# Kernel optimization log

Hardware: AMD Instinct MI355X
Metric: run time of the kernel (lower is better)

The kernel has to match this reference:

```python
import jax
import jax.numpy as jnp
from jax import lax
import numpy as np

D_MODEL = 1024
BATCH = 8
SEQ = 8192
DEPTH = 1
DEC_BATCH = 32
DEC_SEQ = 32
PAST_LEN = 4096

CHUNK = 64
N_META = 16
Q_BLOCK = 128
EPS = 1e-6
NEG_INF = -1e30
MLA_HEADS = 8
MLA_Q_LORA = 384
MLA_KV_LORA = 256
MLA_NOPE = 64
MLA_ROPE = 32
MLA_QK_DIM = MLA_NOPE + MLA_ROPE
MLA_V = 64
MLA_WIDTH = MLA_HEADS * MLA_V
MLA_SCALE = MLA_QK_DIM ** -0.5
ROPE_THETA = 10000.0
FOX_HEADS = 8
FOX_HEAD_DIM = 64
FOX_WIDTH = FOX_HEADS * FOX_HEAD_DIM
FOX_SCALE = FOX_HEAD_DIM ** -0.5
FORGET_BIAS_INIT = 3.0
D_MIX = MLA_WIDTH + FOX_WIDTH
IN_SPLIT_SIZES = (MLA_Q_LORA, MLA_KV_LORA, MLA_ROPE, FOX_WIDTH, FOX_WIDTH, FOX_WIDTH, FOX_HEADS)
D_IN = sum(IN_SPLIT_SIZES)
IN_SPLIT_POINTS = tuple(int(v) for v in np.cumsum(IN_SPLIT_SIZES)[:-1])
D_FF = ((8 * D_MODEL + 3 * 256 - 1) // (3 * 256)) * 256


def rms_norm(x, g):
    xf = x.astype(jnp.float32)
    y = xf * lax.rsqrt(jnp.mean(xf * xf, axis=-1, keepdims=True) + EPS)
    return (y * g.astype(jnp.float32)).astype(x.dtype)


def rope(x, pos):
    half = MLA_ROPE // 2
    inv_freq = ROPE_THETA ** (-jnp.arange(half, dtype=jnp.float32) / half)
    ang = pos.astype(jnp.float32)[:, None] * inv_freq[None, :]
    cos = jnp.cos(ang)[None, :, None, :]
    sin = jnp.sin(ang)[None, :, None, :]
    xf = x.astype(jnp.float32)
    x1, x2 = xf[..., :half], xf[..., half:]
    return jnp.concatenate([x1 * cos - x2 * sin, x2 * cos + x1 * sin], axis=-1).astype(x.dtype)


def attend(q, k, v, scale, valid, bias=None):
    s = jnp.einsum('bqhd,bkhd->bhqk', q, k).astype(jnp.float32) * scale
    if bias is not None:
        s = s + bias
    if valid is not None:
        s = jnp.where(valid, s, NEG_INF)
    p = jax.nn.softmax(s, axis=-1).astype(v.dtype)
    return jnp.einsum('bhqk,bkhd->bqhd', p, v)


def fox_bias(cum_q, cum_k):
    return jnp.transpose(cum_q, (0, 2, 1))[..., :, None] - jnp.transpose(cum_k, (0, 2, 1))[..., None, :]


def project(h, pos, w_in, b_forget, q_norm, w_uq, kv_norm):
    B, L, _ = h.shape
    proj = h @ w_in
    c_q, c_kv, k_r, f_q, f_k, f_v, f_logit = jnp.split(proj, IN_SPLIT_POINTS, axis=-1)
    q = (rms_norm(c_q, q_norm) @ w_uq).reshape(B, L, MLA_HEADS, MLA_QK_DIM)
    q_mla = jnp.concatenate([q[..., :MLA_NOPE], rope(q[..., MLA_NOPE:], pos)], axis=-1)
    latent = rms_norm(c_kv, kv_norm)
    k_rope = rope(k_r[:, :, None, :], pos)[:, :, 0, :]
    heads = lambda a: a.reshape(B, L, FOX_HEADS, FOX_HEAD_DIM)
    log_f = jax.nn.log_sigmoid(f_logit.astype(jnp.float32) + b_forget.astype(jnp.float32))
    return q_mla, latent, k_rope, heads(f_q), heads(f_k), heads(f_v), log_f


def expand_mla_kv(latent, k_rope, w_ukv):
    B, K, _ = latent.shape
    kv = (latent @ w_ukv).reshape(B, K, MLA_HEADS, MLA_NOPE + MLA_V)
    k = jnp.concatenate([kv[..., :MLA_NOPE],
                         jnp.broadcast_to(k_rope[:, :, None, :], (B, K, MLA_HEADS, MLA_ROPE))], axis=-1)
    return k, kv[..., MLA_NOPE:]


def mix_prompt(h, w_in, b_forget, q_norm, w_uq, kv_norm, w_ukv):
    B, L, _ = h.shape
    idx = jnp.arange(L)
    cid = jnp.where(idx < N_META, -1, (idx - N_META) // CHUNK)
    q_mla, latent, k_rope, f_q, f_k, f_v, log_f = project(h, idx, w_in, b_forget, q_norm, w_uq, kv_norm)
    k_mla, v_mla = expand_mla_kv(latent, k_rope, w_ukv)
    cum = jnp.cumsum(log_f, axis=1)

    def block(start):
        take = lambda a: lax.dynamic_slice_in_dim(a, start, Q_BLOCK, axis=1)
        q_idx = start + jnp.arange(Q_BLOCK)
        q_cid = lax.dynamic_slice_in_dim(cid, start, Q_BLOCK, axis=0)
        o_a = attend(take(q_mla), k_mla, v_mla, MLA_SCALE, cid[None, :] <= q_cid[:, None])
        o_b = attend(take(f_q), f_k, f_v, FOX_SCALE, idx[None, :] <= q_idx[:, None],
                     fox_bias(take(cum), cum))
        return jnp.concatenate([o_a.reshape(B, Q_BLOCK, MLA_WIDTH),
                                o_b.reshape(B, Q_BLOCK, FOX_WIDTH)], axis=-1)

    out = lax.map(block, jnp.arange(0, L, Q_BLOCK))
    mixed = jnp.moveaxis(out, 0, 1).reshape(B, L, D_MIX)
    return mixed, (latent, k_rope, f_k, f_v, log_f)


def mix_sample(h, c_lat, c_kr, c_fk, c_fv, c_lf, w_in, b_forget, q_norm, w_uq, kv_norm, w_ukv):
    B, S, _ = h.shape
    past = c_lat.shape[1]
    pos = past + jnp.arange(S)
    q_mla, latent, k_rope, f_q, f_k, f_v, log_f = project(h, pos, w_in, b_forget, q_norm, w_uq, kv_norm)
    k_mla, v_mla = expand_mla_kv(jnp.concatenate([c_lat, latent], axis=1),
                                 jnp.concatenate([c_kr, k_rope], axis=1), w_ukv)
    o_a = attend(q_mla, k_mla, v_mla, MLA_SCALE, None)
    cum = jnp.cumsum(jnp.concatenate([c_lf.astype(jnp.float32), log_f], axis=1), axis=1)
    valid = jnp.arange(past + S)[None, :] <= pos[:, None]
    o_b = attend(f_q, jnp.concatenate([c_fk, f_k], axis=1), jnp.concatenate([c_fv, f_v], axis=1),
                 FOX_SCALE, valid, fox_bias(cum[:, past:], cum))
    mixed = jnp.concatenate([o_a.reshape(B, S, MLA_WIDTH), o_b.reshape(B, S, FOX_WIDTH)], axis=-1)
    return mixed, (latent, k_rope, f_k, f_v, log_f)


def finish_layer(x, mixed, w_out, norm_ffn, w_gate, w_up, w_down):
    x = x + mixed @ w_out
    h = rms_norm(x, norm_ffn)
    return x + (jax.nn.silu(h @ w_gate) * (h @ w_up)) @ w_down


def setup_inputs(seed: int = 0) -> dict:
    key = jax.random.key(seed)
    ks = jax.random.split(key, 22)
    nrm = lambda k, shape, scale=1.0: scale * jax.random.normal(k, shape, jnp.float32)
    gain = lambda k, shape: 1.0 + 0.02 * jax.random.normal(k, shape, jnp.float32)
    return {
        'x_prompt': nrm(ks[0], (BATCH, SEQ, D_MODEL)),
        'x_sample': nrm(ks[1], (DEC_BATCH, DEC_SEQ, D_MODEL)),
        'cache_mla_latent': nrm(ks[2], (DEPTH, DEC_BATCH, PAST_LEN, MLA_KV_LORA)),
        'cache_mla_krope': nrm(ks[3], (DEPTH, DEC_BATCH, PAST_LEN, MLA_ROPE)),
        'cache_fox_k': nrm(ks[4], (DEPTH, DEC_BATCH, PAST_LEN, FOX_HEADS, FOX_HEAD_DIM)),
        'cache_fox_v': nrm(ks[5], (DEPTH, DEC_BATCH, PAST_LEN, FOX_HEADS, FOX_HEAD_DIM)),
        'cache_fox_logf': jax.nn.log_sigmoid(FORGET_BIAS_INIT + nrm(ks[6], (DEPTH, DEC_BATCH, PAST_LEN, FOX_HEADS))),
        'meta_tokens': nrm(ks[7], (N_META, D_MODEL)),
        'norm_mix': gain(ks[8], (DEPTH, D_MODEL)),
        'w_in': nrm(ks[9], (DEPTH, D_MODEL, D_IN), D_MODEL ** -0.5),
        'b_forget': FORGET_BIAS_INIT + 0.5 * nrm(ks[10], (DEPTH, FOX_HEADS)),
        'mla_q_norm': gain(ks[11], (DEPTH, MLA_Q_LORA)),
        'w_mla_uq': nrm(ks[12], (DEPTH, MLA_Q_LORA, MLA_HEADS * MLA_QK_DIM), MLA_Q_LORA ** -0.5),
        'mla_kv_norm': gain(ks[13], (DEPTH, MLA_KV_LORA)),
        'w_mla_ukv': nrm(ks[14], (DEPTH, MLA_KV_LORA, MLA_HEADS * (MLA_NOPE + MLA_V)), MLA_KV_LORA ** -0.5),
        'w_out': nrm(ks[15], (DEPTH, D_MIX, D_MODEL), D_MIX ** -0.5),
        'norm_ffn': gain(ks[16], (DEPTH, D_MODEL)),
        'w_ffn_gate': nrm(ks[17], (DEPTH, D_MODEL, D_FF), D_MODEL ** -0.5),
        'w_ffn_up': nrm(ks[18], (DEPTH, D_MODEL, D_FF), D_MODEL ** -0.5),
        'w_ffn_down': nrm(ks[19], (DEPTH, D_FF, D_MODEL), D_FF ** -0.5),
        'norm_final': gain(ks[20], (D_MODEL,)),
    }


def reference(x_prompt, x_sample, cache_mla_latent, cache_mla_krope, cache_fox_k, cache_fox_v,
              cache_fox_logf, meta_tokens, norm_mix, w_in, b_forget, mla_q_norm, w_mla_uq,
              mla_kv_norm, w_mla_ukv, w_out, norm_ffn, w_ffn_gate, w_ffn_up, w_ffn_down, norm_final):
    B = x_prompt.shape[0]
    L = N_META + x_prompt.shape[1]
    L_pad = -(-L // Q_BLOCK) * Q_BLOCK
    xp = jnp.concatenate([jnp.broadcast_to(meta_tokens[None].astype(x_prompt.dtype), (B, N_META, D_MODEL)),
                          x_prompt], axis=1)
    xp = jnp.pad(xp, ((0, 0), (0, L_pad - L), (0, 0)))
    xs = x_sample
    prompt_rows = []
    sample_rows = []
    for l in range(DEPTH):
        mix_w = (w_in[l], b_forget[l], mla_q_norm[l], w_mla_uq[l], mla_kv_norm[l], w_mla_ukv[l])
        ffn_w = (w_out[l], norm_ffn[l], w_ffn_gate[l], w_ffn_up[l], w_ffn_down[l])
        mixed, rows = mix_prompt(rms_norm(xp, norm_mix[l]), *mix_w)
        xp = finish_layer(xp, mixed, *ffn_w)
        prompt_rows.append(rows)
        mixed, rows = mix_sample(rms_norm(xs, norm_mix[l]), cache_mla_latent[l], cache_mla_krope[l],
                                 cache_fox_k[l], cache_fox_v[l], cache_fox_logf[l], *mix_w)
        xs = finish_layer(xs, mixed, *ffn_w)
        sample_rows.append(rows)
    y_prompt = rms_norm(xp[:, N_META:L], norm_final)
    y_sample = rms_norm(xs, norm_final)
    lat_p, kr_p, fk_p, fv_p, lf_p = [jnp.stack([r[i][:, :L] for r in prompt_rows]) for i in range(5)]
    lat_s, kr_s, fk_s, fv_s, lf_s = [jnp.stack([r[i] for r in sample_rows]) for i in range(5)]
    return (y_prompt, y_sample, lat_p, kr_p, fk_p, fv_p, lf_p, lat_s, kr_s, fk_s, fv_s, lf_s)
```

## Files before the change

kernel.hip:

```cpp
#include <hip/hip_runtime.h>
#include <hip/hip_cooperative_groups.h>
#include <cstdio>
#include <cstdint>
namespace cg = cooperative_groups;
namespace pg8 {
#define PG8_LAS __attribute__((address_space(3)))
typedef unsigned short bf16_t;
typedef short bf16x8 __attribute__((ext_vector_type(8)));
typedef float f32x4 __attribute__((ext_vector_type(4)));
typedef unsigned u32x4 __attribute__((ext_vector_type(4)));
constexpr int BM = 256, BK = 64, HALF = 128, HTB = HALF * BK * 2  , STAGE_BYTES = 8 * HTB, NXCD = 8, WGM = 8;

__host__ __device__ __forceinline__ int lds_byte(int r, int c) { const int st = (r >> 4) * 2 + (c >> 5), rr = r & 15, cc = c & 31, ob = rr * 64 + cc * 2; return st * 1024 + (ob ^ (((ob >> 9) & 1) << 5)); }
__host__ __device__ __forceinline__ void stage_rc(int b, int& R, int& C) { const int st = b / 1024, sb = b % 1024, swz = sb ^ (((sb >> 9) & 1) << 5); R = (st >> 1) * 16 + swz / 64; C = (st & 1) * 32 + (swz % 64) / 2; }
__host__ __device__ __forceinline__ int perm32(int rho) { const int n = rho >> 4, i = rho & 15; return 8 * (i >> 2) + 4 * n + (i & 3); }

struct Unit { int pm, pn, ko; };
struct Gemm { const bf16_t* A; const bf16_t* Bt; int M, N, K, ld; };

struct StaticOrder {
    int nM, nN, nwg, G, c;
    __host__ __device__ void init(int M, int N, int G_, int c_) { nM = M / BM; nN = N / BM; nwg = nM * nN; G = G_; c = c_; }
    __host__ __device__ bool next(int i, Unit& u) const {
        const long L = (long)i * G + c; if (L >= nwg) return false;
// ... 647 lines not shown
}
template <int NKB>
DI void attn_sm_b(f32x16 (&s)[NKB], float& l, bf16x8 (&pf)[NKB][2]) {
    float ls = 0.f;
#pragma unroll
    for (int blk = 0; blk < NKB; ++blk)
#pragma unroll
        for (int r = 0; r < 16; ++r) { s[blk][r] = __builtin_amdgcn_exp2f(s[blk][r]); ls += s[blk][r]; }
    l += ls;
#pragma unroll
    for (int blk = 0; blk < NKB; ++blk)
#pragma unroll
        for (int s2 = 0; s2 < 2; ++s2) {
            const u32x4 w = (u32x4){pk2(s[blk][8 * s2 + 0], s[blk][8 * s2 + 1]), pk2(s[blk][8 * s2 + 2], s[blk][8 * s2 + 3]),
                                    pk2(s[blk][8 * s2 + 4], s[blk][8 * s2 + 5]), pk2(s[blk][8 * s2 + 6], s[blk][8 * s2 + 7])};
            pf[blk][s2] = __builtin_bit_cast(bf16x8, w);
        }
}
template <int NKB>
DI void attn_pv(const LAS unsigned char* Vb, const bf16x8 (&pf)[NKB][2], f32x16 (&o)[2], int lane) {
    const int hi = lane >> 5, q4 = (lane & 15) >> 2, p4 = lane & 3, gb = (lane >> 4) & 1;
    const LAS unsigned char* vp = Vb + (4 * hi + q4) * VP + 32 * gb + 8 * p4;
#pragma unroll
    for (int blk = 0; blk < NKB; ++blk)
#pragma unroll
        for (int s2 = 0; s2 < 2; ++s2)
#pragma unroll
            for (int d = 0; d < 2; ++d) {
                const LAS unsigned char* a = vp + (blk * 32 + 16 * s2) * VP + d * 64;
                const s16x4 lo = vtr(a), hi4 = vtr(a + 8 * VP);
                const bf16x8 vf = __builtin_shufflevector(lo, hi4, 0, 1, 2, 3, 4, 5, 6, 7);
                o[d] = MFMA32(vf, pf[blk][s2], o[d]);
            }
}
template <int NKB>
DI void attn_sm_pv(f32x16 (&s)[NKB], float& l, const LAS unsigned char* Vb, f32x16 (&o)[2], int lane) {
    const int hi = lane >> 5, q4 = (lane & 15) >> 2, p4 = lane & 3, gb = (lane >> 4) & 1;
    const LAS unsigned char* vp = Vb + (4 * hi + q4) * VP + 32 * gb + 8 * p4;
    float ls0 = 0.f, ls1 = 0.f;
#pragma unroll
    for (int blk = 0; blk < NKB; ++blk) {
#pragma unroll
        for (int r = 0; r < 16; r += 2) { s[blk][r] = __builtin_amdgcn_exp2f(s[blk][r]); s[blk][r + 1] = __builtin_amdgcn_exp2f(s[blk][r + 1]); ls0 += s[blk][r]; ls1 += s[blk][r + 1]; }
#pragma unroll
        for (int s2 = 0; s2 < 2; ++s2) {
            const u32x4 w = (u32x4){pk2(s[blk][8 * s2 + 0], s[blk][8 * s2 + 1]), pk2(s[blk][8 * s2 + 2], s[blk][8 * s2 + 3]),
                                    pk2(s[blk][8 * s2 + 4], s[blk][8 * s2 + 5]), pk2(s[blk][8 * s2 + 6], s[blk][8 * s2 + 7])};
            const bf16x8 pfr = __builtin_bit_cast(bf16x8, w);
#pragma unroll
            for (int d = 0; d < 2; ++d) {
                const LAS unsigned char* a = vp + (blk * 32 + 16 * s2) * VP + d * 64;
                const s16x4 lo = vtr(a), hi4 = vtr(a + 8 * VP);
                const bf16x8 vf = __builtin_shufflevector(lo, hi4, 0, 1, 2, 3, 4, 5, 6, 7);
                o[d] = MFMA32(vf, pfr, o[d]);
            }
        }
    }
    l += ls0 + ls1;
}
DI void attn_store_o(bf16_t* orow, const f32x16 (&o)[2], float l, int hi) {
    l = l + __shfl_xor(l, 32);
    const float inv = 1.0f / l;
#pragma unroll
    for (int d = 0; d < 2; ++d)
#pragma unroll
        for (int g = 0; g < 4; ++g)
            *(u32x2*)(orow + d * 32 + 8 * g + 4 * hi) = (u32x2){pk2(o[d][4 * g] * inv, o[d][4 * g + 1] * inv), pk2(o[d][4 * g + 2] * inv, o[d][4 * g + 3] * inv)};
}

constexpr int A_K0 = 0, A_KSZ = 2 * 15360, A_V0 = 2 * A_KSZ, A_VSZ = 2 * 64 * VP, A_TP = A_V0 + 2 * A_VSZ, A_CBN = A_TP + 1024, A_FLG = A_CBN + 64;
template <bool FOX>
DI void attn_prompt_unit(const Params& p, LAS unsigned char* lds, int b, int h, int qb) {
    constexpr int DK = FOX ? 64 : 96, CPR = DK / 8, NK = ACfg<DK>::NK, KP = ACfg<DK>::KP;
    unsigned char* ws = p.ws;
    int tid_o = threadIdx.x; asm volatile("" : "+v"(tid_o));
    const int tid = tid_o, lane = tid & 63, wid = __builtin_amdgcn_readfirstlane(tid >> 6), r32 = lane & 31, hi = lane >> 5;
    const bf16_t* kh = (const bf16_t*)(ws + (FOX ? WS_FKH : WS_KNH)) + (size_t)h * RT * 64; const bf16_t* vh = (const bf16_t*)(ws + (FOX ? WS_FVH : WS_VMH)) + (size_t)h * RT * 64;
    const bf16_t* krb = (const bf16_t*)(ws + WS_KR); const float* LC = (const float*)(ws + WS_LC); const float* TT = (const float*)(ws + WS_TT);
    bf16_t* mixed = (bf16_t*)(ws + WS_MIXED);
    LAS float* TPs = (LAS float*)(lds + A_TP);
    __syncthreads();
    if (FOX && wid == 0) {
        float t[4];
#pragma unroll
        for (int i = 0; i < 4; ++i) t[i] = TT[(size_t)(b * 256 + 4 * lane + i) * 8 + h];
        float e[4]; e[0] = 0.f; e[1] = t[0]; e[2] = t[0] + t[1]; e[3] = e[2] + t[2]; const float tot = e[3] + t[3];
        float inc = tot;
#pragma unroll
        for (int off = 1; off < 64; off <<= 1) { const float v = __shfl_up(inc, off); if (lane >= off) inc += v; }
        const float ex = inc - tot;
#pragma unroll
        for (int i = 0; i < 4; ++i) TPs[4 * lane + i] = ex + e[i];
    }
    __syncthreads();
    const float ref = FOX ? TPs[8 * qb] : 0.f;
    const float tpmeta = FOX ? -TT[(size_t)(NGRP - 1) * 8 + h] : 0.f;
    const int qrow = b * SEQ + 256 * qb + 32 * wid + r32;
    bf16x8 qf[DK / 16 + 1];
    f32x16 o[2];
#pragma unroll
    for (int r = 0; r < 16; ++r) { o[0][r] = 0.f; o[1][r] = 0.f; }
    float rref = 0.f, l = 0.f, rmin = 0.f, qkb = 0.f;
    f32x16 negm;
#pragma unroll
    for (int r = 0; r < 16; ++r) negm[r] = 0.f;
    LAS float* CBN = (LAS float*)(lds + A_CBN); LAS int* FLG = (LAS int*)(lds + A_FLG);
    bool done = false;
    const int ktmax = 4 * qb + 3, mykt = 4 * qb + (wid >> 1);
    const int vj = tid >> 3, vp = tid & 7, rj = tid >> 2, rp = tid & 3;
    u32x4 rk0_0, rk0_1, rk1_0 = (u32x4){0, 0, 0, 0}, rk1_1 = (u32x4){0, 0, 0, 0}, rv_0, rv_1; float rb_0 = 0.f, rb_1 = 0.f;
#define TROW0(kt) ((kt) < 0 ? RM0 : b * SEQ + 64 * (kt))
#define JOFF(kt, j) ((kt) < 0 ? ((j) >= 48 ? (j) - 48 : 0) : (j))
#define LOADKV(kt, U) do { const int r0_ = TROW0(kt); \
        { const unsigned of_ = (unsigned)(JOFF(kt, vj) * 64 + vp * 8) * 2u; \
          rk0_##U = *(const u32x4*)((const char*)(kh + (size_t)r0_ * 64) + of_); rv_##U = *(const u32x4*)((const char*)(vh + (size_t)r0_ * 64) + of_); } \
        if (!FOX) { \
               if (tid < 256) { const char* rb_ = (const char*)(krb + (size_t)r0_ * 32); rk1_##U = *(const u32x4*)(rb_ + (unsigned)(JOFF(kt, rj) * 32 + rp * 8) * 2u); } } \
        if (tid < 64) { rb_##U = 0.f; \
          if (FOX) { const float tp = (kt) < 0 ? tpmeta : TPs[2 * (kt) + (tid >> 5)]; rb_##U = -(*(const float*)((const char*)(LC + (size_t)r0_ * 8 + h) + (unsigned)JOFF(kt, tid) * 32u) + tp - ref) * LOG2E; } \
          if ((kt) < 0 && tid < 48) rb_##U = NEGF; } \
    } while (0)
#define STOREKV(slot, U) do { LAS unsigned char* B_ = lds + A_K0 + (slot) * A_KSZ + (U) * 64 * KP; \
        *(LAS u32x4*)(B_ + vj * KP + vp * 16) = rk0_##U; \
        if (!FOX && tid < 256) *(LAS u32x4*)(B_ + rj * KP + (8 + rp) * 16) = rk1_##U; \
        if (FOX && tid < 64) { *(LAS u32x4*)(B_ + tid * KP + DK * 2) = bias_chunk(rb_##U); *(LAS u32x4*)(B_ + tid * KP + DK * 2 + 16) = (u32x4){0u, 0u, 0u, 0u}; } \
        *(LAS u32x4*)(lds + A_V0 + (slot) * A_VSZ + (U) * 64 * VP + vj * VP + vp * 16) = rv_##U; \
        if (FOX && tid == 63) CBN[(slot) * 2 + (U)] = rb_##U; \
    } while (0)
#define COMPUTE(kt, slot, U) do { \
        if (FOX && !first && !done && CBN[(slot) * 2 + (U)] + qkb - rmin < -130.0f) done = true;     \
        if ((kt) <= mykt && !done) { \
            const int mm = (FOX && (kt) == mykt) ? 2 : ((!FOX && (kt) < 0) ? 1 : 0); \
            attn_qk<DK, 2>(lds + A_K0 + (slot) * A_KSZ + (U) * 64 * KP, qf, sA, lane, negm); \
            attn_sm_a<2, !FOX>(sA, o, rref, l, qf[DK / 16], first, mm, 32 * (wid & 1), lane, rmin, negm); \
            first = false; \
            attn_sm_pv<2>(sA, l, lds + A_V0 + (slot) * A_VSZ + (U) * 64 * VP, o, lane); } } while (0)
    const int Smax = 2 * qb + 1;
    LOADKV(2 * Smax + 1, 0); LOADKV(2 * Smax, 1);
    load_qfrags<DK, FOX>(p, b * SEQ + 256 * qb + 32 * wid, r32, h, hi, qf);
    if (FOX) {
        float a = 0.f, c = 0.f;
#pragma unroll
        for (int i = 0; i < 8; ++i) { const float x0 = bf2f((unsigned short)qf[0][i]), x1 = bf2f((unsigned short)qf[1][i]), x2 = bf2f((unsigned short)qf[2][i]), x3 = bf2f((unsigned short)qf[3][i]);
            a += x0 * x0 + x1 * x1; c += x2 * x2 + x3 * x3; }
        a += __shfl_xor(a, 32); c += __shfl_xor(c, 32);
#pragma unroll
        for (int off = 1; off < 32; off <<= 1) { a = fmaxf(a, __shfl_xor(a, off)); c = fmaxf(c, __shfl_xor(c, off)); }
        const unsigned* kn2 = (const unsigned*)(ws + WS_KINF) + 2 * h;
        qkb = 1.02f * (sqrtf(a * __uint_as_float(kn2[0])) + sqrtf(c * __uint_as_float(kn2[1])));
    }
    STOREKV(Smax & 1, 0); STOREKV(Smax & 1, 1);
    __syncthreads();
    f32x16 sA[2];
    bool first = true;
    if (wid >= 4) __builtin_amdgcn_s_setprio(1);
#pragma unroll 1
    for (int S = Smax; S >= -1; --S) {
        const int slot = S & 1;
        if (S >= 1) { LOADKV(2 * S - 1, 0); LOADKV(2 * S - 2, 1); } else if (S == 0) { LOADKV(-1, 0); }
        if (S >= 0) { COMPUTE(2 * S + 1, slot, 0); COMPUTE(2 * S, slot, 1); } else { COMPUTE(-1, slot, 0); }
        if (S >= 1) { STOREKV(slot ^ 1, 0); STOREKV(slot ^ 1, 1); } else if (S == 0) { STOREKV(slot ^ 1, 0); }
        if (FOX && lane == 0) FLG[slot * 8 + wid] = done ? 1 : 0;
        __syncthreads();
        if (FOX) { const i32x4 f0 = *(const LAS i32x4*)(FLG + slot * 8), f1 = *(const LAS i32x4*)(FLG + slot * 8 + 4);
            if ((f0.x & f0.y & f0.z & f0.w & f1.x & f1.y & f1.z & f1.w) != 0) break; }
    }
    __builtin_amdgcn_s_setprio(0);
#undef LOADKV
#undef STOREKV
#undef COMPUTE
#undef TROW0
#undef JOFF
    attn_store_o(mixed + (size_t)qrow * 1024 + (FOX ? 512 : 0) + h * 64, o, l, hi);
}

constexpr int SWB = 14336, S_V = 7680, S_TP = S_V + 32 * VP;
constexpr int M_O = 0, M_ML = 65536;
template <bool FOX>
DI void attn_sample_unit(const Params& p, LAS unsigned char* lds0, int sb, int h) {
    constexpr int DK = FOX ? 64 : 96, CPR = DK / 8, NK = ACfg<DK>::NK, KP = ACfg<DK>::KP, NKC = 32 * CPR / 64;
    unsigned char* ws = p.ws;
    int tid_o = threadIdx.x; asm volatile("" : "+v"(tid_o));
    const int tid = tid_o, lane = tid & 63, wid = __builtin_amdgcn_readfirstlane(tid >> 6), r32 = lane & 31, hi = lane >> 5;
    LAS unsigned char* lds = lds0 + wid * SWB;
    const bf16_t* kh = (const bf16_t*)(ws + (FOX ? WS_FKH : WS_KNH)) + (size_t)h * RT * 64; const bf16_t* vh = (const bf16_t*)(ws + (FOX ? WS_FVH : WS_VMH)) + (size_t)h * RT * 64;
    const bf16_t* knc = (const bf16_t*)(ws + WS_KNC) + (size_t)h * 131072 * 64; const bf16_t* vmc = (const bf16_t*)(ws + WS_VMC) + (size_t)h * 131072 * 64;
    const bf16_t* krb = (const bf16_t*)(ws + WS_KR); const bf16_t* ckr = (const bf16_t*)(ws + WS_CKR);
    const float* LC = (const float*)(ws + WS_LC); const float* CLC = (const float*)(ws + WS_CLC); const float* CTT = (const float*)(ws + WS_CTT);
    const float* cfk = p.in[4]; const float* cfv = p.in[5];
    bf16_t* mixed = (bf16_t*)(ws + WS_MIXED);
    LAS float* TPs = (LAS float*)(lds + S_TP);
    __syncthreads();
    float tall = 0.f;
    if (FOX) {
        const float t0 = CTT[(size_t)(sb * 128 + 2 * lane) * 8 + h], t1 = CTT[(size_t)(sb * 128 + 2 * lane + 1) * 8 + h];
        const float tot = t0 + t1; float inc = tot;
#pragma unroll
        for (int off = 1; off < 64; off <<= 1) { const float v = __shfl_up(inc, off); if (lane >= off) inc += v; }
        const float ex = inc - tot;
        TPs[2 * lane] = ex; TPs[2 * lane + 1] = ex + t0;
        tall = __shfl(inc, 63);
    }
    const int row0 = RS0 + sb * 32, qrow = row0 + r32;
    bf16x8 qf[DK / 16 + 1];
    load_qfrags<DK, FOX>(p, row0, r32, h, hi, qf);
    f32x16 o[2];
#pragma unroll
    for (int r = 0; r < 16; ++r) { o[0][r] = 0.f; o[1][r] = 0.f; }
    float rref = 0.f, l = 0.f, rmin = 0.f;
    f32x16 negm;
#pragma unroll
    for (int r = 0; r < 16; ++r) negm[r] = 0.f;
    f32x16 s1[1];
    bool first = true;
    if (wid == 0) {
        const char* nk_ = (const char*)(kh + (size_t)row0 * 64); const char* nv_ = (const char*)(vh + (size_t)row0 * 64);
#pragma unroll
        for (int i = 0; i < 4; ++i) { const unsigned off = (unsigned)(((lane >> 3) + 8 * i) * 64 + (lane & 7) * 8) * 2u;
            *(LAS u32x4*)(lds + (lane >> 3) * KP + (lane & 7) * 16 + i * 8 * KP) = *(const u32x4*)(nk_ + off); *(LAS u32x4*)(lds + S_V + (lane >> 3) * VP + (lane & 7) * 16 + i * 8 * VP) = *(const u32x4*)(nv_ + off); }
        if (!FOX) { const char* nr_ = (const char*)(krb + (size_t)row0 * 32);
#pragma unroll
            for (int i = 0; i < 2; ++i) *(LAS u32x4*)(lds + (lane >> 2) * KP + (8 + (lane & 3)) * 16 + i * 16 * KP) = *(const u32x4*)(nr_ + (unsigned)((lane >> 2) * 32 + (lane & 3) * 8) * 2u + i * 16 * 64); }
        if (FOX && lane < 32) { const float bv = FOX ? -(*(const float*)((const char*)(LC + (size_t)row0 * 8 + h) + (unsigned)lane * 32u)) * LOG2E : 0.f;
            *(LAS u32x4*)(lds + lane * KP + DK * 2) = bias_chunk(bv); *(LAS u32x4*)(lds + lane * KP + DK * 2 + 16) = (u32x4){0u, 0u, 0u, 0u}; }
        asm volatile("s_waitcnt lgkmcnt(0)" ::: "memory");
        attn_qk<DK, 1>(lds, qf, s1, lane, negm);
        attn_sm_a<1, !FOX>(s1, o, rref, l, qf[DK / 16], true, FOX ? 2 : 0, 0, lane, rmin, negm);
        attn_sm_pv<1>(s1, l, lds + S_V, o, lane);
        first = false;
    }
    const size_t crow0 = (size_t)sb * PAST;
    const unsigned ldk0 = (lane >> 3) * KP + (lane & 7) * 16, ldv0 = S_V + (lane >> 3) * VP + (lane & 7) * 16;
    const unsigned so0 = FOX ? (unsigned)((lane >> 3) * 512 + h * 64 + (lane & 7) * 8) * 4u : (unsigned)((lane >> 3) * 64 + (lane & 7) * 8) * 2u;
    constexpr unsigned SROW8 = FOX ? 8u * 512u * 4u : 8u * 64u * 2u;
    if (FOX) {
        f32x4 rk[4][2], rv[4][2]; float rc = 0.f;
#define LOADC(tt) do { const char* kb_ = (const char*)(cfk + (crow0 + 32 * (tt)) * 512); const char* vb_ = (const char*)(cfv + (crow0 + 32 * (tt)) * 512); \
            _Pragma("unroll") for (int i = 0; i < 4; ++i) { const unsigned so_ = so0 + i * SROW8; rk[i][0] = *(const f32x4*)(kb_ + so_); rk[i][1] = *(const f32x4*)(kb_ + so_ + 16); rv[i][0] = *(const f32x4*)(vb_ + so_); rv[i][1] = *(const f32x4*)(vb_ + so_ + 16); } \
            if (lane < 32) rc = *(const float*)((const char*)(CLC + (crow0 + 32 * (tt)) * 8 + h) + (unsigned)lane * 32u); } while (0)
        LOADC(127 - wid);
#pragma unroll 1
        for (int t = 127 - wid; t >= 0; t -= 8) {
#if 0
            for (int i = 0; i < 4; ++i) { const unsigned so_ = so0 + i * SROW8; rk[i][0] = *(const f32x4*)(kb_ + so_); rk[i][1] = *(const f32x4*)(kb_ + so_ + 16); rv[i][0] = *(const f32x4*)(vb_ + so_); rv[i][1] = *(const f32x4*)(vb_ + so_ + 16); }
#endif
#pragma unroll
            for (int i = 0; i < 4; ++i) { *(LAS u32x4*)(lds + ldk0 + i * 8 * KP) = pack8(rk[i][0], rk[i][1]); *(LAS u32x4*)(lds + ldv0 + i * 8 * VP) = pack8(rv[i][0], rv[i][1]); }
            if (lane < 32) { *(LAS u32x4*)(lds + lane * KP + DK * 2) = bias_chunk(-(rc + TPs[t] - tall) * LOG2E); *(LAS u32x4*)(lds + lane * KP + DK * 2 + 16) = (u32x4){0u, 0u, 0u, 0u}; }
            if (t >= 8) LOADC(t - 8);
            asm volatile("s_waitcnt lgkmcnt(0)" ::: "memory");
            attn_qk<DK, 1>(lds, qf, s1, lane, negm);
            attn_sm_a<1, !FOX>(s1, o, rref, l, qf[DK / 16], first, 0, 0, lane, rmin, negm);
            attn_sm_pv<1>(s1, l, lds + S_V, o, lane);
            first = false;
        }
#undef LOADC
    } else {
        const unsigned ro0 = (unsigned)((lane >> 2) * 32 + (lane & 3) * 8) * 2u, rld0 = (lane >> 2) * KP + (8 + (lane & 3)) * 16;
        u32x4 rk[4], rr[2], rv[4];
#define LOADC(tt) do { const char* kb_ = (const char*)(knc + (crow0 + 32 * (tt)) * 64); const char* vb_ = (const char*)(vmc + (crow0 + 32 * (tt)) * 64); const char* rb_ = (const char*)(ckr + (crow0 + 32 * (tt)) * 32); \
            _Pragma("unroll") for (int i = 0; i < 4; ++i) { const unsigned so_ = so0 + i * SROW8; rk[i] = *(const u32x4*)(kb_ + so_); rv[i] = *(const u32x4*)(vb_ + so_); } \
            _Pragma("unroll") for (int i = 0; i < 2; ++i) rr[i] = *(const u32x4*)(rb_ + ro0 + i * 16 * 64); } while (0)
        LOADC(127 - wid);
#pragma unroll 1
        for (int t = 127 - wid; t >= 0; t -= 8) {
#pragma unroll
            for (int i = 0; i < 4; ++i) { *(LAS u32x4*)(lds + ldk0 + i * 8 * KP) = rk[i]; *(LAS u32x4*)(lds + ldv0 + i * 8 * VP) = rv[i]; }
#pragma unroll
            for (int i = 0; i < 2; ++i) *(LAS u32x4*)(lds + rld0 + i * 16 * KP) = rr[i];
            if (t >= 8) LOADC(t - 8);
            asm volatile("s_waitcnt lgkmcnt(0)" ::: "memory");
            attn_qk<DK, 1>(lds, qf, s1, lane, negm);
            attn_sm_a<1, !FOX>(s1, o, rref, l, qf[DK / 16], first, 0, 0, lane, rmin, negm);
            attn_sm_pv<1>(s1, l, lds + S_V, o, lane);
            first = false;
        }
#undef LOADC
    }
    l = l + __shfl_xor(l, 32);
    __syncthreads();
    {
        LAS float* MO = (LAS float*)(lds0 + M_O) + (size_t)(wid * 32 + r32) * 64; LAS float* ML = (LAS float*)(lds0 + M_ML) + (wid * 32 + r32) * 2;
#pragma unroll
        for (int d = 0; d < 2; ++d)
#pragma unroll
            for (int g = 0; g < 4; ++g) *(LAS f32x4*)(MO + d * 32 + 8 * g + 4 * hi) = (f32x4){o[d][4 * g], o[d][4 * g + 1], o[d][4 * g + 2], o[d][4 * g + 3]};
        if (hi == 0) { ML[0] = rref; ML[1] = l; }
    }
    __syncthreads();
    {
        const int q = tid >> 4, c4 = (tid & 15) * 4;
        const LAS float* ML = (const LAS float*)(lds0 + M_ML) + q * 2; const LAS float* MO = (const LAS float*)(lds0 + M_O) + q * 64 + c4;
        float M = ML[0];
#pragma unroll
        for (int w = 1; w < 8; ++w) M = fmaxf(M, ML[w * 64]);
        float L = 0.f; f32x4 acc = (f32x4){0.f, 0.f, 0.f, 0.f};
#pragma unroll
        for (int w = 0; w < 8; ++w) { const float f = __builtin_amdgcn_exp2f(ML[w * 64] - M); L += ML[w * 64 + 1] * f; acc = acc + *(const LAS f32x4*)(MO + w * 2048) * f; }
        const float inv = 1.0f / L;
        *(u32x2*)((char*)(mixed + (size_t)row0 * 1024 + (FOX ? 512 : 0) + h * 64) + (unsigned)(q * 1024 + c4) * 2u) = (u32x2){pk2(acc.x * inv, acc.y * inv), pk2(acc.z * inv, acc.w * inv)};
    }
}

constexpr int NPHASE = 10;
__global__ void __launch_bounds__(512, 2) mega_fwd(Params p) {
    extern __shared__ __attribute__((aligned(16))) unsigned char lds_raw[];
    LAS unsigned char* lds = (LAS unsigned char*)lds_raw;
    __builtin_assume(__builtin_amdgcn_workitem_id_y() == 0); __builtin_assume(__builtin_amdgcn_workitem_id_z() == 0);
    cg::grid_group grid = cg::this_grid();
    unsigned char* ws = p.ws;
    const int tid = threadIdx.x, lane = tid & 63, wid = __builtin_amdgcn_readfirstlane(tid >> 6);
    const int G = gridDim.x, gw = blockIdx.x * 8 + wid, NGW = G * 8, gt = blockIdx.x * 512 + tid, NGT = G * 512;
    const int lo = p.ph_lo, hi = p.ph_hi;
#ifdef PH_ONLY
#define IN(k) ((k) == PH_ONLY && lo <= (k) && (k) < hi)
#else
#define IN(k) (lo <= (k) && (k) < hi)
#endif
#define SEAM(k) do { if (IN(k) && IN((k) + 1)) grid.sync(); } while (0)
#define PHASE_IDS() int tid_q = threadIdx.x; asm volatile("" : "+v"(tid_q)); const int lane = tid_q & 63, gt = blockIdx.x * 512 + tid_q; (void)gt; (void)lane

    if (IN(0)) {
        PHASE_IDS();
        LAS float* scr = (LAS float*)(lds + wid * 8448);
        constexpr int I_IN = 16 * 70, I_UQ = 6 * 24, I_UKV = 4 * 32, I_OUT = 16 * 32, I_G = 16 * 88, I_D = 44 * 32;
        constexpr int NITEMS = I_IN + I_UQ + I_UKV + I_OUT + 2 * I_G + I_D;
        for (int it = gw; it < NITEMS; it += NGW) {
            int r = it;
            if (r < I_IN) { p0_transpose_item(p.in[9], 1024, DIN, ((bf16_t*)(ws + WS_WIN)), 1, scr, r, lane); continue; } r -= I_IN;
            if (r < I_UQ) { p0_transpose_item(p.in[12], 384, 768, ((bf16_t*)(ws + WS_WUQ)), 4, scr, r, lane); continue; } r -= I_UQ;
            if (r < I_UKV) { p0_transpose_item(p.in[14], 256, 1024, ((bf16_t*)(ws + WS_WUKV)), 0, scr, r, lane); continue; } r -= I_UKV;
            if (r < I_OUT) { p0_transpose_item(p.in[15], 1024, 1024, ((bf16_t*)(ws + WS_WOUT)), 0, scr, r, lane); continue; } r -= I_OUT;
            if (r < I_G) { p0_transpose_item(p.in[17], 1024, DFF, ((bf16_t*)(ws + WS_WGU)), 2, scr, r, lane, p.in[16]); continue; } r -= I_G;
            if (r < I_G) { p0_transpose_item(p.in[18], 1024, DFF, ((bf16_t*)(ws + WS_WGU)), 3, scr, r, lane, p.in[16]); continue; } r -= I_G;
            p0_transpose_item(p.in[19], DFF, 1024, ((bf16_t*)(ws + WS_WDN)), 0, scr, r, lane);
        }
        if (gt < 16) ((unsigned*)(ws + WS_KINF))[gt] = 0u;
        for (int c = gt; c < RT; c += NGT) { ((float*)(ws + WS_SS1))[c] = 0.f; ((float*)(ws + WS_SS2))[c] = 0.f; }
        for (int c = gt; c < 88 * 128; c += NGT) ((u32x4*)(((bf16_t*)(ws + WS_WIN)) + (size_t)680 * 1024))[c] = (u32x4){0, 0, 0, 0};
        bf16_t* XN = (bf16_t*)(ws + WS_XN);
        for (int r0 = gw; r0 < RT; r0 += 2 * NGW) {
            const int r1 = r0 + NGW;
            const float* xa = x_of_row(p, r0); const float* xb = r1 < RT ? x_of_row(p, r1) : nullptr;
            if (xa && xb) { norm_rows2_to_bf16(xa, xb, p.in[8], XN + (size_t)r0 * DM, XN + (size_t)r1 * DM, lane); continue; }
#pragma unroll 1
            for (int k = 0; k < 2; ++k) { const int r = k ? r1 : r0; if (r >= RT) break; const float* xr = k ? xb : xa;
                if (xr) norm_row_to_bf16(xr, p.in[8], XN + (size_t)r * DM, lane);
                else { ((u32x4*)(XN + (size_t)r * DM))[lane] = (u32x4){0, 0, 0, 0}; ((u32x4*)(XN + (size_t)r * DM))[lane + 64] = (u32x4){0, 0, 0, 0}; } }
        }
        for (int i = gt; i < LP * 16; i += NGT) rope_entry((float*)(ws + WS_ROPE), i);
        { const float* cl = p.in[2]; bf16_t* CLAT = (bf16_t*)(ws + WS_CLAT);
          for (int c = gt; c < 131072 * 32; c += NGT) { const f32x4 a = ((const f32x4*)cl)[2 * (size_t)c], b2 = ((const f32x4*)cl)[2 * (size_t)c + 1]; ((u32x4*)CLAT)[c] = pack8(a, b2); }
          const float* ck = p.in[3]; bf16_t* CKR = (bf16_t*)(ws + WS_CKR);
          for (int c = gt; c < 131072 * 4; c += NGT) { const f32x4 a = ((const f32x4*)ck)[2 * (size_t)c], b2 = ((const f32x4*)ck)[2 * (size_t)c + 1]; ((u32x4*)CKR)[c] = pack8(a, b2); } }
        for (int g = gw; g < 4096; g += NGW) cache_cum_group(p.in[6], (float*)(ws + WS_CLC), (float*)(ws + WS_CTT), g, lane);
    }
    SEAM(0);
    if (IN(1)) {
        { pg8::Gemm g{(const bf16_t*)(ws + WS_XN), ((bf16_t*)(ws + WS_WIN)), RT, 2304, 1024}; pg8::StaticOrder S; S.init(RT, 2304, G, (int)blockIdx.x);
          EpiG1 E{(bf16_t*)(ws + WS_PROJC), (bf16_t*)(ws + WS_FQ), (bf16_t*)(ws + WS_FKH), (bf16_t*)(ws + WS_FVH), p.out, (unsigned*)(ws + WS_KINF)};
          pg8::gemm_phase<EpiG1, pg8::StaticOrder, false, true>(lds, g, S, E); }
        { pg8::Gemm g{(const bf16_t*)(ws + WS_CLAT), ((bf16_t*)(ws + WS_WUKV)), 131072, 1024, 256}; pg8::StaticOrder S; S.init(131072, 1024, G, (int)blockIdx.x);
          EpiKV E{(bf16_t*)(ws + WS_KNC), (bf16_t*)(ws + WS_VMC), (size_t)131072};
          pg8::gemm_phase<EpiKV, pg8::StaticOrder, false, true>(lds, g, S, E); }
    }
    SEAM(1);
    if (IN(2)) { PHASE_IDS(); for (int gi = gw; gi < NGRP; gi += NGW) p2_group(p, gi, lane); }
    SEAM(2);
    if (IN(3)) {
        { pg8::Gemm g{(const bf16_t*)(ws + WS_CQN), ((bf16_t*)(ws + WS_WUQ)), RT, 768, 384}; pg8::StaticOrder S; S.init(RT, 768, G, (int)blockIdx.x);
          EpiBf16 E{(bf16_t*)(ws + WS_QMLA), 768};
          pg8::gemm_phase<EpiBf16, pg8::StaticOrder, false, true>(lds, g, S, E); }
        { pg8::Gemm g{(const bf16_t*)(ws + WS_LATN), ((bf16_t*)(ws + WS_WUKV)), RT, 1024, 256}; pg8::StaticOrder S; S.init(RT, 1024, G, (int)blockIdx.x);
          EpiKV E{(bf16_t*)(ws + WS_KNH), (bf16_t*)(ws + WS_VMH), (size_t)RT};
          pg8::gemm_phase<EpiKV, pg8::StaticOrder, false, true>(lds, g, S, E); }
    }
    SEAM(3);
    if (IN(4)) {
        const int bx = blockIdx.x;
        if (G == 256) {
#pragma unroll 1
            for (int r = 15; r >= 0; --r) {
                if (r == (bx & 15)) {
#pragma unroll 1
                    for (int k = 0; k < 2; ++k) { const int u = 2 * bx + k, sb = u >> 4, h = u & 7;
                        if ((u >> 3) & 1) attn_sample_unit<true>(p, lds, sb, h); else attn_sample_unit<false>(p, lds, sb, h); }
                }
                const int j = r >> 1, type = (r ^ bx) & 1, bh = (bx >> 1) & 63, q4 = (bx & 1) + 2 * (bx >> 7), qb = 4 * j + ((j & 1) ? 3 - q4 : q4);
                if (type) attn_prompt_unit<true>(p, lds, bh >> 3, (bh + j) & 7, qb); else attn_prompt_unit<false>(p, lds, bh >> 3, bh & 7, qb);
            }
        } else {
            for (int su = 2 * bx; su < 512; su += 2 * G) {
#pragma unroll 1
                for (int k = 0; k < 2; ++k) { const int u = su + k, sb = u >> 4, h = u & 7;
                    if ((u >> 3) & 1) attn_sample_unit<true>(p, lds, sb, h); else attn_sample_unit<false>(p, lds, sb, h); }
            }
            for (int ui = bx; ui < 4096; ui += G) {
                const int qb = 31 - (ui >> 7), c = ui & 127, type = c >> 6, b = (c >> 3) & 7, h = c & 7;
                if (type) attn_prompt_unit<true>(p, lds, b, h, qb); else attn_prompt_unit<false>(p, lds, b, h, qb);
            }
        }
    }
    SEAM(4);
    if (IN(5)) {
        pg8::Gemm g{(const bf16_t*)(ws + WS_MIXED), ((bf16_t*)(ws + WS_WOUT)), RT, 1024, 1024}; pg8::StaticOrder S; S.init(RT, 1024, G, (int)blockIdx.x);
        EpiRes E{p.in[0], p.in[1], (bf16_t*)(ws + WS_HN), (float*)(ws + WS_SS1)};
        pg8::gemm_phase<EpiRes, pg8::StaticOrder, true, true>(lds, g, S, E);
    }
    if (IN(5) && IN(7)) grid.sync();
    if (IN(7)) {
        pg8::Gemm g{(const bf16_t*)(ws + WS_HN), ((bf16_t*)(ws + WS_WGU)), RT, 2 * DFF, 1024}; pg8::StaticOrder S; S.init(RT, 2 * DFF, G, (int)blockIdx.x);
        EpiSwiglu E{(bf16_t*)(ws + WS_ACT), (const float*)(ws + WS_SS1)};
        pg8::gemm_phase<EpiSwiglu, pg8::StaticOrder, true, true>(lds, g, S, E);
    }
    SEAM(7);
    if (IN(8)) {
        pg8::Gemm g{(const bf16_t*)(ws + WS_ACT), ((bf16_t*)(ws + WS_WDN)), RS0, 1024, DFF, 0}; pg8::StaticOrder S; S.init(RS0, 1024, G, (int)blockIdx.x);
        EpiAcc E{(bf16_t*)(ws + WS_HN), (float*)(ws + WS_SS2)};
        pg8::gemm_phase<EpiAcc, pg8::StaticOrder, true, true>(lds, g, S, E);
        { pg8::Gemm g2{(const bf16_t*)(ws + WS_ACT), ((bf16_t*)(ws + WS_WDN)), RT, 1024, 256, DFF}; SplitOrder S2{(int)blockIdx.x};
          EpiPart E2{(float*)(ws + WS_XPART)};
          pg8::gemm_phase<EpiPart, SplitOrder, false, true>(lds, g2, S2, E2); }
    }
    SEAM(8);
    if (IN(9)) {
        PHASE_IDS();
        const bf16_t* x2b = (const bf16_t*)(ws + WS_HN); const float* ss2 = (const float*)(ws + WS_SS2); const float* g = p.in[20];
        f32x4 gg[4];
#pragma unroll
        for (int j = 0; j < 4; ++j) gg[j] = ((const f32x4*)g)[4 * lane + j];
        for (int r = RS0 + gw; r < RM0; r += NGW) {
            const u32x4 w0 = ((const u32x4*)(x2b + (size_t)r * DM))[2 * lane], w1 = ((const u32x4*)(x2b + (size_t)r * DM))[2 * lane + 1];
            f32x4 v[4];
            v[0] = (f32x4){__uint_as_float(w0.x << 16), __uint_as_float(w0.x & 0xffff0000u), __uint_as_float(w0.y << 16), __uint_as_float(w0.y & 0xffff0000u)};
            v[1] = (f32x4){__uint_as_float(w0.z << 16), __uint_as_float(w0.z & 0xffff0000u), __uint_as_float(w0.w << 16), __uint_as_float(w0.w & 0xffff0000u)};
            v[2] = (f32x4){__uint_as_float(w1.x << 16), __uint_as_float(w1.x & 0xffff0000u), __uint_as_float(w1.y << 16), __uint_as_float(w1.y & 0xffff0000u)};
            v[3] = (f32x4){__uint_as_float(w1.z << 16), __uint_as_float(w1.z & 0xffff0000u), __uint_as_float(w1.w << 16), __uint_as_float(w1.w & 0xffff0000u)};
            const float* xp = (const float*)(ws + WS_XPART) + (size_t)(r - RS0) * 1024 + 16 * lane;
#pragma unroll 1
            for (int ks = 0; ks < 11; ++ks) {
#pragma unroll
                for (int j = 0; j < 4; ++j) v[j] = v[j] + ((const f32x4*)(xp + (size_t)ks * 1024 * 1024))[j]; }
            float sq = 0.f;
#pragma unroll
            for (int j = 0; j < 4; ++j) sq += (v[j].x * v[j].x + v[j].y * v[j].y) + (v[j].z * v[j].z + v[j].w * v[j].w);
            const float rstd = 1.0f / sqrtf(wave_sum(sq) * (1.0f / DM) + EPS);
            f32x4* o4 = (f32x4*)(p.out + (size_t)r * DM) + 4 * lane;
#pragma unroll
            for (int j = 0; j < 4; ++j) o4[j] = v[j] * rstd * gg[j];
        }
        for (int rb = gw; rb < RS0; rb += 4 * NGW) {
            u32x4 w0[4], w1[4]; float sr[4];
#pragma unroll
            for (int k = 0; k < 4; ++k) { const int r = rb + k * NGW; const u32x4* src = (const u32x4*)(x2b + (size_t)(r < RS0 ? r : rb) * DM); w0[k] = src[2 * lane]; w1[k] = src[2 * lane + 1]; sr[k] = ss2[r < RS0 ? r : rb]; }
#pragma unroll
            for (int k = 0; k < 4; ++k) { const int r = rb + k * NGW; if (r >= RS0) break;
                const float rstd = 1.0f / sqrtf(sr[k] * (1.0f / DM) + EPS);
                f32x4* o4 = (f32x4*)(p.out + (size_t)r * DM) + 4 * lane;
                o4[0] = (f32x4){__uint_as_float(w0[k].x << 16), __uint_as_float(w0[k].x & 0xffff0000u), __uint_as_float(w0[k].y << 16), __uint_as_float(w0[k].y & 0xffff0000u)} * rstd * gg[0];
                o4[1] = (f32x4){__uint_as_float(w0[k].z << 16), __uint_as_float(w0[k].z & 0xffff0000u), __uint_as_float(w0[k].w << 16), __uint_as_float(w0[k].w & 0xffff0000u)} * rstd * gg[1];
                o4[2] = (f32x4){__uint_as_float(w1[k].x << 16), __uint_as_float(w1[k].x & 0xffff0000u), __uint_as_float(w1[k].y << 16), __uint_as_float(w1[k].y & 0xffff0000u)} * rstd * gg[2];
                o4[3] = (f32x4){__uint_as_float(w1[k].z << 16), __uint_as_float(w1[k].z & 0xffff0000u), __uint_as_float(w1[k].w << 16), __uint_as_float(w1[k].w & 0xffff0000u)} * rstd * gg[3];
            }
        }
    }
#undef IN
#undef SEAM
}

#ifndef MK_N_LAUNCHES
#define MK_N_LAUNCHES 1
#endif
extern "C" void kernel_launch(void* const* d_in, const int* in_sizes, int n_in, void* d_out, int out_size, void* d_ws, size_t ws_size, hipStream_t stream) {
    static int grid = 0;
    if (grid == 0) {
        if (n_in != 21 || (size_t)out_size != O_END || ws_size < WS_END) { fprintf(stderr, "kernel_launch: unexpected shapes n_in %d out %d ws %zu (need %zu)\n", n_in, out_size, ws_size, (size_t)WS_END); grid = -1; return; }
        int dev = 0, cus = 0, per_cu = 0;
        hipGetDevice(&dev); hipDeviceGetAttribute(&cus, hipDeviceAttributeMultiprocessorCount, dev);
        if (hipFuncSetAttribute((const void*)mega_fwd, hipFuncAttributeMaxDynamicSharedMemorySize, LDS_BYTES) != hipSuccess) { fprintf(stderr, "kernel_launch: hipFuncSetAttribute failed\n"); grid = -1; return; }
        if (hipOccupancyMaxActiveBlocksPerMultiprocessor(&per_cu, (const void*)mega_fwd, 512, LDS_BYTES) != hipSuccess || per_cu < 1) { fprintf(stderr, "kernel_launch: occupancy query says %d\n", per_cu); per_cu = 1; }
        (void)hipGetLastError();
        grid = cus;
    }
    if (grid < 0) return;
    Params prm{};
    for (int i = 0; i < 21; ++i) prm.in[i] = (const float*)d_in[i];
    prm.out = (float*)d_out; prm.ws = (unsigned char*)d_ws;
#if MK_N_LAUNCHES == 1
    prm.ph_lo = 0; prm.ph_hi = NPHASE;
    void* args[] = {&prm};
    hipError_t e = hipLaunchCooperativeKernel((const void*)mega_fwd, dim3(grid), dim3(512), args, LDS_BYTES, stream);
    if (e != hipSuccess) fprintf(stderr, "cooperative launch failed: %s (grid %d)\n", hipGetErrorString(e), grid);
#ifdef PROBE_EXTRA_PHASE
    { Params q2 = prm; q2.ph_lo = PROBE_EXTRA_PHASE; q2.ph_hi = PROBE_EXTRA_PHASE + 1; hipLaunchKernelGGL(mega_fwd, dim3(grid), dim3(512), LDS_BYTES, stream, q2); }
#endif
#else
    for (int k = 0; k < NPHASE; ++k) { prm.ph_lo = k; prm.ph_hi = k + 1; hipLaunchKernelGGL(mega_fwd, dim3(grid), dim3(512), LDS_BYTES, stream, prm); }
#endif
}
```

Before: 3.924 ms.

## Replace cooperative grid.sync with hierarchical per-XCD atomic barrier

```diff
diff --git a/kernel.hip b/kernel.hip
--- a/kernel.hip
+++ b/kernel.hip
@@ -973,6 +973,77 @@
     }
 }
 
+#define XB_TMO      128
+#define XB_XCNT(j)  (256  + 64 * (j))
+#define XB_XSUB(j)  (1280 + 64 * (j))
+#define XB_XGEN(j)  (2304 + 64 * (j))
+#define XB_TOP      3328
+#define XB_TOPGEN   3392
+#define XCD_BAR_WORDS 3456
+#define XB_SPIN_CAP (1u << 18)
+
+__device__ __forceinline__ unsigned xb_ld(unsigned* p)              { return __hip_atomic_load(p, __ATOMIC_RELAXED, __HIP_MEMORY_SCOPE_AGENT); }
+__device__ __forceinline__ unsigned xb_add(unsigned* p, unsigned v) { return __hip_atomic_fetch_add(p, v, __ATOMIC_RELAXED, __HIP_MEMORY_SCOPE_AGENT); }
+__device__ __forceinline__ unsigned xb_xcc_id() { return (unsigned)__builtin_amdgcn_s_getreg((3 << 11) | 20) & 0xFu; }
+#define XB_SPIN(cond, bar) do { unsigned _sp = 0; while (cond) { __builtin_amdgcn_s_sleep(1); \
+    if ((++_sp & 255u) == 0u) { if (xb_ld(&(bar)[XB_TMO])) break; if (_sp > XB_SPIN_CAP) { atomicAdd(&(bar)[XB_TMO], 1u); break; } } } } while (0)
+
+struct XcdBarrier {
+    unsigned* bar; unsigned x;
+    volatile LAS unsigned* st;
+};
+
+__device__ __forceinline__ XcdBarrier xcd_barrier_post(unsigned* bar, volatile LAS unsigned* st) {
+    XcdBarrier b; b.bar = bar; b.x = xb_xcc_id(); b.st = st;
+    if (threadIdx.x == 0) (void)xb_add(&bar[XB_XCNT(b.x)], 1u);
+    return b;
+}
+__device__ __forceinline__ void xcd_barrier_complete(unsigned* bar, unsigned x, unsigned& nloc, unsigned& nx) {
+    const unsigned G = gridDim.x * gridDim.y * gridDim.z;
+    unsigned sum, cnt, mine, sp = 0u;
+    for (;;) {
+        sum = 0u; cnt = 0u; mine = 0u;
+#pragma unroll
+        for (unsigned j = 0; j < 16; ++j) { const unsigned c = xb_ld(&bar[XB_XCNT(j)]); sum += c; cnt += (c > 0u) ? 1u : 0u; mine = (j == x) ? c : mine; }
+        if (sum == G) break;
+        __builtin_amdgcn_s_sleep(1);
+        if ((++sp & 255u) == 0u) { if (xb_ld(&bar[XB_TMO])) break; if (sp > XB_SPIN_CAP) { atomicAdd(&bar[XB_TMO], 1u); break; } }
+    }
+    nloc = mine > 0u ? mine : 1u; nx = cnt > 0u ? cnt : 1u;
+}
+
+__device__ __forceinline__ void xcd_barrier(const XcdBarrier& b) {
+    asm volatile("s_waitcnt vmcnt(0)" ::: "memory");
+    __syncthreads();
+    if (threadIdx.x == 0) {
+        unsigned* bar = b.bar;
+        __builtin_amdgcn_s_waitcnt(0);
+        unsigned nloc = b.st[0], nx = b.st[1];
+        if (nloc == 0u) { xcd_barrier_complete(bar, b.x, nloc, nx); b.st[0] = nloc; b.st[1] = nx; }
+        const unsigned old = xb_add(&bar[XB_XSUB(b.x)], 1u);
+        const unsigned gen = old / nloc;
+        if (old + 1u == (gen + 1u) * nloc) {
+            __builtin_amdgcn_fence(__ATOMIC_RELEASE, "agent");
+            asm volatile("s_waitcnt vmcnt(0)" ::: "memory");
+            const unsigned og = xb_add(&bar[XB_TOP], 1u);
+            const unsigned tg = og / nx;
+            if (og + 1u == (tg + 1u) * nx) xb_add(&bar[XB_TOPGEN], 1u);
+            else XB_SPIN(xb_ld(&bar[XB_TOPGEN]) == tg, bar);
+            __builtin_amdgcn_fence(__ATOMIC_ACQUIRE, "agent");
+            xb_add(&bar[XB_XGEN(b.x)], 1u);
+            asm volatile("s_waitcnt vmcnt(0)" ::: "memory");
+        } else {
+            XB_SPIN(xb_ld(&bar[XB_XGEN(b.x)]) == gen, bar);
+            __builtin_amdgcn_fence(__ATOMIC_ACQUIRE, "agent");
+            asm volatile("s_waitcnt vmcnt(0)" ::: "memory");
+        }
+    }
+    __syncthreads();
+}
+
+
+constexpr size_t WS_XBAR = 800 * 1024;
+constexpr int LDS_XB = LDS_BYTES - 64;
 constexpr int NPHASE = 10;
 __global__ void __launch_bounds__(512, 2) mega_fwd(Params p) {
     extern __shared__ __attribute__((aligned(16))) unsigned char lds_raw[];
@@ -983,12 +1054,16 @@
     const int tid = threadIdx.x, lane = tid & 63, wid = __builtin_amdgcn_readfirstlane(tid >> 6);
     const int G = gridDim.x, gw = blockIdx.x * 8 + wid, NGW = G * 8, gt = blockIdx.x * 512 + tid, NGT = G * 512;
     const int lo = p.ph_lo, hi = p.ph_hi;
+    if (threadIdx.x < 2) ((volatile LAS unsigned*)(lds + LDS_XB))[threadIdx.x] = 0u;
+    __syncthreads();
+    XcdBarrier xbar; xbar.bar = (unsigned*)(ws + WS_XBAR); xbar.x = 0; xbar.st = nullptr;
+    if (hi - lo > 1) xbar = xcd_barrier_post((unsigned*)(ws + WS_XBAR), (volatile LAS unsigned*)(lds + LDS_XB));
 #ifdef PH_ONLY
 #define IN(k) ((k) == PH_ONLY && lo <= (k) && (k) < hi)
 #else
 #define IN(k) (lo <= (k) && (k) < hi)
 #endif
-#define SEAM(k) do { if (IN(k) && IN((k) + 1)) grid.sync(); } while (0)
+#define SEAM(k) do { if (IN(k) && IN((k) + 1)) { if ((k) == 0) grid.sync(); else xcd_barrier(xbar); } } while (0)
 #define PHASE_IDS() int tid_q = threadIdx.x; asm volatile("" : "+v"(tid_q)); const int lane = tid_q & 63, gt = blockIdx.x * 512 + tid_q; (void)gt; (void)lane
 
     if (IN(0)) {
@@ -1078,7 +1153,7 @@
         EpiRes E{p.in[0], p.in[1], (bf16_t*)(ws + WS_HN), (float*)(ws + WS_SS1)};
         pg8::gemm_phase<EpiRes, pg8::StaticOrder, true, true>(lds, g, S, E);
     }
-    if (IN(5) && IN(7)) grid.sync();
+    if (IN(5) && IN(7)) xcd_barrier(xbar);
     if (IN(7)) {
         pg8::Gemm g{(const bf16_t*)(ws + WS_HN), ((bf16_t*)(ws + WS_WGU)), RT, 2 * DFF, 1024}; pg8::StaticOrder S; S.init(RT, 2 * DFF, G, (int)blockIdx.x);
         EpiSwiglu E{(bf16_t*)(ws + WS_ACT), (const float*)(ws + WS_SS1)};
@@ -1158,6 +1233,7 @@
     for (int i = 0; i < 21; ++i) prm.in[i] = (const float*)d_in[i];
     prm.out = (float*)d_out; prm.ws = (unsigned char*)d_ws;
 #if MK_N_LAUNCHES == 1
+    (void)hipMemsetAsync((unsigned char*)d_ws + WS_XBAR, 0, 16384, stream);
     prm.ph_lo = 0; prm.ph_hi = NPHASE;
     void* args[] = {&prm};
     hipError_t e = hipLaunchCooperativeKernel((const void*)mega_fwd, dim3(grid), dim3(512), args, LDS_BYTES, stream);
```

Result: faster. 3.844 ms (-2.0%).
